# Kernel tuning notes

Measured on AMD Instinct MI355X. Metric: run time of the kernel, lower is better.

The kernel has to match this reference:

```python
import math
import jax, jax.numpy as jnp
from jax import lax

D_MODEL = 1024
BATCH = 8
SEQ = 2048
DEPTH = 1
DEC_BATCH = 128
DEC_SEQ = 4

MIX_SSM = D_MODEL // 2
MIX_CONV = D_MODEL - MIX_SSM
SSM_GROUP_CH = 16
SSM_GROUPS = MIX_SSM // SSM_GROUP_CH
SSM_STATE = 64
CONV_K = 3
N_MEM = 256
XATTN_HEADS = 4
XATTN_HEAD_DIM = D_MODEL // XATTN_HEADS
D_FF = 256 * ((8 * D_MODEL // 3 + 255) // 256)
FFN_CONV_K = 3
EPS = 1e-6


F32 = jnp.float32


def rms_norm(x, g):
    xf = x.astype(F32)
    y = xf * lax.rsqrt(jnp.mean(xf * xf, axis=-1, keepdims=True) + EPS)
    return (y * g.astype(F32)).astype(x.dtype)


def causal_dwconv(x, w, prev):
    k = w.shape[0]
    t = x.shape[1]
    xp = jnp.concatenate([prev.astype(x.dtype), x], axis=1)
    y = xp[:, 0:t] * w[0]
    for j in range(1, k):
        y = y + xp[:, j:j + t] * w[j]
    return y, xp[:, t:]


def _complex_affine_combine(e1, e2):
    ar1, ai1, br1, bi1 = e1
    ar2, ai2, br2, bi2 = e2
    return (ar2 * ar1 - ai2 * ai1,
            ar2 * ai1 + ai2 * ar1,
            ar2 * br1 - ai2 * bi1 + br2,
            ar2 * bi1 + ai2 * br1 + bi2)


def s5_ssm(u, A_re, A_im, log_dt, B_re, B_im, C_re, C_im, D, s0):
    b, t, _ = u.shape
    G, P, N = SSM_GROUPS, SSM_GROUP_CH, SSM_STATE
    uf = u.astype(F32).reshape(b, t, G, P)
    dt = jnp.exp(log_dt.astype(F32))[:, None]
    lr = A_re.astype(F32)
    li = A_im.astype(F32)
    mag = jnp.exp(dt * lr)
    ph = dt * li
    ar = mag * jnp.cos(ph)
    ai = mag * jnp.sin(ph)
    den = lr * lr + li * li
    cr = ((ar - 1.0) * lr + ai * li) / den
    ci = (ai * lr - (ar - 1.0) * li) / den
    Br = B_re.astype(F32)
    Bi = B_im.astype(F32)
    bbr = cr[..., None] * Br - ci[..., None] * Bi
    bbi = cr[..., None] * Bi + ci[..., None] * Br
    bu_r = jnp.einsum('gnp,btgp->tbgn', bbr, uf)
    bu_i = jnp.einsum('gnp,btgp->tbgn', bbi, uf)
    a_r = jnp.broadcast_to(ar[None, None], (t, 1, G, N))
    a_i = jnp.broadcast_to(ai[None, None], (t, 1, G, N))
    acum_r, acum_i, s_r, s_i = lax.associative_scan(
        _complex_affine_combine, (a_r, a_i, bu_r, bu_i), axis=0)
    if s0 is not None:
        s0r = s0[0].astype(F32)[None]
        s0i = s0[1].astype(F32)[None]
        s_r, s_i = (s_r + acum_r * s0r - acum_i * s0i,
                    s_i + acum_r * s0i + acum_i * s0r)
    y = (jnp.einsum('gpn,tbgn->btgp', C_re.astype(F32), s_r)
         - jnp.einsum('gpn,tbgn->btgp', C_im.astype(F32), s_i)
         + D.astype(F32) * uf)
    return (y.reshape(b, t, MIX_SSM).astype(u.dtype),
            s_r[-1].astype(u.dtype), s_i[-1].astype(u.dtype))


def memory_kv(mem, g, w_k, w_v):
    b = mem.shape[0]
    m = rms_norm(mem, g)
    k = (m @ w_k).reshape(b, N_MEM, XATTN_HEADS, XATTN_HEAD_DIM)
    v = (m @ w_v).reshape(b, N_MEM, XATTN_HEADS, XATTN_HEAD_DIM)
    return k, v


def cross_attention(h, k, v, w_q, w_xo):
    b, t, _ = h.shape
    q = (h @ w_q).reshape(b, t, XATTN_HEADS, XATTN_HEAD_DIM)
    s = jnp.einsum('bthd,bmhd->bhtm', q, k.astype(q.dtype)).astype(F32) * (XATTN_HEAD_DIM ** -0.5)
    pr = jax.nn.softmax(s, axis=-1).astype(h.dtype)
    o = jnp.einsum('bhtm,bmhd->bthd', pr, v.astype(h.dtype)).reshape(b, t, XATTN_HEADS * XATTN_HEAD_DIM)
    return o @ w_xo


def decoder_layer(x, mem_k, mem_v, prev, p):
    b = x.shape[0]
    if prev is None:
        s0 = None
        conv_prev = jnp.zeros((b, CONV_K - 1, MIX_CONV), x.dtype)
        ffn_prev = jnp.zeros((b, FFN_CONV_K - 1, D_FF), x.dtype)
    else:
        s0 = (prev[0], prev[1])
        conv_prev, ffn_prev = prev[2], prev[3]

    h = rms_norm(x, p['norm_mix'])
    z = h @ p['w_in']
    u, xin, bg, cg = jnp.split(z, [MIX_SSM, MIX_SSM + MIX_CONV, MIX_SSM + 2 * MIX_CONV], axis=-1)
    y_ssm, s_re, s_im = s5_ssm(u, p['ssm_A_re'], p['ssm_A_im'], p['ssm_log_dt'], p['ssm_B_re'],
                               p['ssm_B_im'], p['ssm_C_re'], p['ssm_C_im'], p['ssm_D'], s0)
    y_ssm = jax.nn.gelu(y_ssm)
    y_ssm = y_ssm * jax.nn.sigmoid(y_ssm @ p['w_glu'] + p['b_glu'])
    conv_y, conv_buf = causal_dwconv(cg * xin, p['conv_w'], conv_prev)
    y_conv = bg * conv_y
    mixed = jnp.concatenate([rms_norm(y_ssm, p['norm_ssm_out']),
                             rms_norm(y_conv, p['norm_conv_out'])], axis=-1)
    x = x + mixed @ p['w_out']

    x = x + cross_attention(rms_norm(x, p['norm_xattn']), mem_k, mem_v, p['w_q'], p['w_xo'])

    h = rms_norm(x, p['norm_ffn'])
    a, ffn_buf = causal_dwconv(h @ p['w_up'], p['ffn_conv_w'], ffn_prev)
    x = x + (jax.nn.gelu(a) * (h @ p['w_gate'])) @ p['w_down']
    return x, (s_re, s_im, conv_buf, ffn_buf)


def setup_inputs(seed: int = 0) -> dict:
    key = jax.random.key(seed)
    ks = iter(jax.random.split(key, 48))
    L, D = DEPTH, D_MODEL
    G, N, P = SSM_GROUPS, SSM_STATE, SSM_GROUP_CH

    def nrm(shape, scale):
        return scale * jax.random.normal(next(ks), shape, F32)

    def gain(shape):
        return 1.0 + nrm(shape, 0.02)

    n_idx = jnp.arange(N, dtype=F32)
    return {
        "x_prompt": nrm((BATCH, SEQ, D), 1.0),
        "x_sample": nrm((DEC_BATCH, DEC_SEQ, D), 1.0),
        "mem_prompt": nrm((BATCH, N_MEM, D), 1.0),
        "cache_mem_k": nrm((L, DEC_BATCH, N_MEM, XATTN_HEADS, XATTN_HEAD_DIM), 1.0),
        "cache_mem_v": nrm((L, DEC_BATCH, N_MEM, XATTN_HEADS, XATTN_HEAD_DIM), 1.0),
        "state_ssm_re": nrm((L, DEC_BATCH, G, N), 0.1),
        "state_ssm_im": nrm((L, DEC_BATCH, G, N), 0.1),
        "state_conv": nrm((L, DEC_BATCH, CONV_K - 1, MIX_CONV), 1.0),
        "state_ffn_conv": nrm((L, DEC_BATCH, FFN_CONV_K - 1, D_FF), 1.0),
        "norm_mix": gain((L, D)),
        "w_in": nrm((L, D, MIX_SSM + 3 * MIX_CONV), D ** -0.5),
        "ssm_A_re": -0.5 + nrm((L, G, N), 0.01),
        "ssm_A_im": math.pi * n_idx + nrm((L, G, N), 0.01),
        "ssm_log_dt": jax.random.uniform(next(ks), (L, G), F32, math.log(1e-3), math.log(1e-1)),
        "ssm_B_re": nrm((L, G, N, P), (2 * P) ** -0.5),
        "ssm_B_im": nrm((L, G, N, P), (2 * P) ** -0.5),
        "ssm_C_re": nrm((L, G, P, N), (2 * N) ** -0.5),
        "ssm_C_im": nrm((L, G, P, N), (2 * N) ** -0.5),
        "ssm_D": nrm((L, G, P), 1.0),
        "w_glu": nrm((L, MIX_SSM, MIX_SSM), MIX_SSM ** -0.5),
        "b_glu": nrm((L, MIX_SSM), 0.02),
        "conv_w": nrm((L, CONV_K, MIX_CONV), CONV_K ** -0.5),
        "norm_ssm_out": gain((L, MIX_SSM)),
        "norm_conv_out": gain((L, MIX_CONV)),
        "w_out": nrm((L, D, D), D ** -0.5),
        "norm_xattn": gain((L, D)),
        "norm_mem": gain((L, D)),
        "w_q": nrm((L, D, XATTN_HEADS * XATTN_HEAD_DIM), D ** -0.5),
        "w_k": nrm((L, D, XATTN_HEADS * XATTN_HEAD_DIM), D ** -0.5),
        "w_v": nrm((L, D, XATTN_HEADS * XATTN_HEAD_DIM), D ** -0.5),
        "w_xo": nrm((L, XATTN_HEADS * XATTN_HEAD_DIM, D), D ** -0.5),
        "norm_ffn": gain((L, D)),
        "w_up": nrm((L, D, D_FF), D ** -0.5),
        "w_gate": nrm((L, D, D_FF), D ** -0.5),
        "ffn_conv_w": nrm((L, FFN_CONV_K, D_FF), FFN_CONV_K ** -0.5),
        "w_down": nrm((L, D_FF, D), D_FF ** -0.5),
        "norm_final": gain((D,)),
    }


def reference(x_prompt, x_sample, mem_prompt, cache_mem_k, cache_mem_v, state_ssm_re, state_ssm_im,
              state_conv, state_ffn_conv, norm_mix, w_in, ssm_A_re, ssm_A_im, ssm_log_dt, ssm_B_re,
              ssm_B_im, ssm_C_re, ssm_C_im, ssm_D, w_glu, b_glu, conv_w, norm_ssm_out, norm_conv_out,
              w_out, norm_xattn, norm_mem, w_q, w_k, w_v, w_xo, norm_ffn, w_up, w_gate, ffn_conv_w,
              w_down, norm_final):
    yp, ys = x_prompt, x_sample
    mk_p, mv_p, sre_p, sim_p, cb_p, fb_p = [], [], [], [], [], []
    sre_s, sim_s, cb_s, fb_s = [], [], [], []
    for l in range(DEPTH):
        p = dict(norm_mix=norm_mix[l], w_in=w_in[l], ssm_A_re=ssm_A_re[l], ssm_A_im=ssm_A_im[l],
                 ssm_log_dt=ssm_log_dt[l], ssm_B_re=ssm_B_re[l], ssm_B_im=ssm_B_im[l],
                 ssm_C_re=ssm_C_re[l], ssm_C_im=ssm_C_im[l], ssm_D=ssm_D[l], w_glu=w_glu[l],
                 b_glu=b_glu[l], conv_w=conv_w[l], norm_ssm_out=norm_ssm_out[l],
                 norm_conv_out=norm_conv_out[l], w_out=w_out[l], norm_xattn=norm_xattn[l],
                 w_q=w_q[l], w_xo=w_xo[l], norm_ffn=norm_ffn[l], w_up=w_up[l], w_gate=w_gate[l],
                 ffn_conv_w=ffn_conv_w[l], w_down=w_down[l])
        mk, mv = memory_kv(mem_prompt, norm_mem[l], w_k[l], w_v[l])
        yp, (a0, a1, a2, a3) = decoder_layer(yp, mk, mv, None, p)
        mk_p.append(mk); mv_p.append(mv)
        sre_p.append(a0); sim_p.append(a1); cb_p.append(a2); fb_p.append(a3)
        ys, (c0, c1, c2, c3) = decoder_layer(
            ys, cache_mem_k[l], cache_mem_v[l],
            (state_ssm_re[l], state_ssm_im[l], state_conv[l], state_ffn_conv[l]), p)
        sre_s.append(c0); sim_s.append(c1); cb_s.append(c2); fb_s.append(c3)
    yp = rms_norm(yp, norm_final)
    ys = rms_norm(ys, norm_final)
    return (yp, ys,
            jnp.stack(mk_p), jnp.stack(mv_p), jnp.stack(sre_p), jnp.stack(sim_p),
            jnp.stack(cb_p), jnp.stack(fb_p),
            jnp.stack(sre_s), jnp.stack(sim_s), jnp.stack(cb_s), jnp.stack(fb_s))
```

## Files before the change

kernel.hip:

```cpp
#include <hip/hip_runtime.h>
#include <hip/hip_cooperative_groups.h>
#include <cstdio>
#include <cstdint>
namespace cg = cooperative_groups;

#define LAS __attribute__((address_space(3)))
typedef unsigned short bf16_t;
typedef short bf16x8 __attribute__((ext_vector_type(8)));
typedef float f32x4 __attribute__((ext_vector_type(4)));
typedef float f32x2 __attribute__((ext_vector_type(2)));
typedef unsigned u32x4 __attribute__((ext_vector_type(4)));
typedef unsigned u32x2 __attribute__((ext_vector_type(2)));

constexpr int D = 1024, NP = 16384, NS = 512, MT = NP + NS;
constexpr int TP = 2048, TS = 4, BP = 8, BS = 128;
constexpr int NZ = 2048, MIX = 512, DFF = 2816, NUG = 2 * DFF;
constexpr int SG = 32, SP = 16, SN = 64, LCH = 64, NCH = TP / LCH;
constexpr int NMEM = 256, NH = 4, HD = 256;
constexpr float EPS = 1e-6f;
constexpr int NWAVES = 8, NTHREADS = 512;

constexpr size_t MiB = 1u << 20;
constexpr size_t WS_WIN = 0;
constexpr size_t WS_WKV = WS_WIN + 4 * MiB;
// ... 233 lines not shown
                    for (int bj = 0; bj < 2; ++bj) { const int col = u.pn * 256 + bj * 128 + wc * 32 + fq * 8;
                        const float* b = first ? xp + (size_t)row * D : (const float*)(X + (size_t)row * D);
                        const f32x4 r0 = *(const f32x4*)(b + col) + acc[ai][bj][m][0], r1 = *(const f32x4*)(b + col + 4) + acc[ai][bj][m][1];
                        float* o = X + (size_t)row * D + col; *(f32x4*)o = r0; *(f32x4*)(o + 4) = r1;
                        if (Hn) { *(u32x4*)(Hn + (size_t)row * D + col) = pack8(r0 * gv[bj][0], r1 * gv[bj][1]);
                            ss += (r0[0] * r0[0] + r0[1] * r0[1]) + (r0[2] * r0[2] + r0[3] * r0[3]) + (r1[0] * r1[0] + r1[1] * r1[1]) + (r1[2] * r1[2] + r1[3] * r1[3]); } }
                    if (Hn) { ss += __shfl_xor(ss, 16); ss += __shfl_xor(ss, 32); if (fq == 0) unsafeAtomicAdd(ssq + row, ss); }
                    asm volatile("" ::: "memory"); }
        } else {
            EPI_ROWS( float* o = PART + ((size_t)u.ks * NS + (row - NP)) * D + col; *(f32x4*)o = v0; *(f32x4*)(o + 4) = v1; )
        }
    }
};
struct EpiQ {
    bf16_t* Q; float* PART; const float* ssq;
    __device__ __forceinline__ void operator()(Acc& acc, const Unit& u, int wr, int wc, int fr, int fq) const {
        if (u.kind == 0) {
#pragma unroll
            for (int ai = 0; ai < 2; ++ai)
#pragma unroll
                for (int m = 0; m < 4; ++m) { const int row = u.pm * 256 + ai * 128 + wr * 64 + m * 16 + fr; const float sc = 0.0625f / sqrtf(ssq[row] * (1.0f / D) + EPS);
#pragma unroll
                    for (int bj = 0; bj < 2; ++bj) { const int col = u.pn * 256 + bj * 128 + wc * 32 + fq * 8; *(u32x4*)(Q + (size_t)row * D + col) = pack8(acc[ai][bj][m][0] * sc, acc[ai][bj][m][1] * sc); } }
        } else {
            EPI_ROWS( float* o = PART + ((size_t)u.ks * NS + (row - NP)) * D + col; *(f32x4*)o = v0 * 0.0625f; *(f32x4*)(o + 4) = v1 * 0.0625f; )
        }
    }
};
struct EpiBf {
    bf16_t* O; int ld; float scale; const float* ssq;
    __device__ __forceinline__ void operator()(Acc& acc, const Unit& u, int wr, int wc, int fr, int fq) const {
#pragma unroll
        for (int ai = 0; ai < 2; ++ai)
#pragma unroll
            for (int m = 0; m < 4; ++m) { const int row = u.pm * 256 + ai * 128 + wr * 64 + m * 16 + fr;
                const float sc = (ssq && row < NP) ? scale / sqrtf(ssq[row] * (1.0f / D) + EPS) : scale;
#pragma unroll
                for (int bj = 0; bj < 2; ++bj) { const int col = u.pn * 256 + bj * 128 + wc * 32 + fq * 8; *(u32x4*)(O + (size_t)row * ld + col) = pack8(acc[ai][bj][m][0] * sc, acc[ai][bj][m][1] * sc); } }
    }
};
struct EpiSoftmax {
    bf16_t* PR; LAS unsigned char* lds;
    __device__ __forceinline__ void operator()(Acc& acc, const Unit& u, int wr, int wc, int fr, int fq) const {
        LAS f32x2* X = (LAS f32x2*)(lds + XCH_OFF);
#pragma unroll
        for (int ai = 0; ai < 2; ++ai)
#pragma unroll
            for (int m = 0; m < 4; ++m) {
                float mx = -3.0e38f;
#pragma unroll
                for (int bj = 0; bj < 2; ++bj)
#pragma unroll
                    for (int n = 0; n < 2; ++n) { const f32x4 x = acc[ai][bj][m][n]; mx = fmaxf(mx, fmaxf(fmaxf(x[0], x[1]), fmaxf(x[2], x[3]))); }
                mx = fmaxf(mx, __shfl_xor(mx, 16)); mx = fmaxf(mx, __shfl_xor(mx, 32));
                float s = 0.f;
#pragma unroll
                for (int bj = 0; bj < 2; ++bj)
#pragma unroll
                    for (int n = 0; n < 2; ++n) { f32x4 x = acc[ai][bj][m][n];
                        x[0] = fast_exp(x[0] - mx); x[1] = fast_exp(x[1] - mx); x[2] = fast_exp(x[2] - mx); x[3] = fast_exp(x[3] - mx);
                        s += (x[0] + x[1]) + (x[2] + x[3]); acc[ai][bj][m][n] = x; }
                s += __shfl_xor(s, 16); s += __shfl_xor(s, 32);
                if (fq == 0) X[(ai * 128 + wr * 64 + m * 16 + fr) * 4 + wc] = (f32x2){mx, s};
            }
        asm volatile("s_waitcnt lgkmcnt(0)" ::: "memory"); __builtin_amdgcn_s_barrier(); asm volatile("" ::: "memory");
#pragma unroll
        for (int ai = 0; ai < 2; ++ai)
#pragma unroll
            for (int m = 0; m < 4; ++m) {
                const int rl = ai * 128 + wr * 64 + m * 16 + fr;
                const f32x2 a = X[rl * 4 + 0], b = X[rl * 4 + 1], c = X[rl * 4 + 2], d = X[rl * 4 + 3];
                const float M = fmaxf(fmaxf(a.x, b.x), fmaxf(c.x, d.x));
                const float tot = a.y * fast_exp(a.x - M) + b.y * fast_exp(b.x - M) + c.y * fast_exp(c.x - M) + d.y * fast_exp(d.x - M);
                const float own = wc == 0 ? a.x : (wc == 1 ? b.x : (wc == 2 ? c.x : d.x));
                const float f = fast_exp(own - M) / tot;
                bf16_t* prow = PR + ((size_t)(u.pm * NH + u.pn) * 256 + rl) * 256;
#pragma unroll
                for (int bj = 0; bj < 2; ++bj) { const int col = bj * 128 + wc * 32 + fq * 8; *(u32x4*)(prow + col) = pack8(acc[ai][bj][m][0] * f, acc[ai][bj][m][1] * f); }
                asm volatile("" ::: "memory");
            }
    }
};

#ifndef ONLY
#define ONLY -1
#endif
#define PH(k) (ONLY < 0 || ONLY == (k))
#define GSYNC() xcd_barrier(xb)
struct Args { const float* in[37]; float* out; unsigned char* ws; };

__device__ __forceinline__ void transpose_item(const float* W, int K, int N, bf16_t* WT, int row_off, LAS float* scr, int item, int lane) {
    const int nblk = N / 32, kb = item / nblk, nb = item % nblk, k0 = 64 * kb, n0 = 32 * nb;
#pragma unroll 8
    for (int i = 0; i < 32; ++i) { const int kk = 2 * i + (lane >> 5); scr[kk * 33 + (lane & 31)] = W[(size_t)(k0 + kk) * N + n0 + (lane & 31)]; }
    asm volatile("s_waitcnt lgkmcnt(0)" ::: "memory");
    const int c = lane & 7;
#pragma unroll
    for (int j = 0; j < 4; ++j) { const int n = (lane >> 3) + 8 * j; const LAS float* s = scr + (8 * c) * 33 + n;
        u32x4 o; o.x = cvt_pk_bf16(s[0 * 33], s[1 * 33]); o.y = cvt_pk_bf16(s[2 * 33], s[3 * 33]); o.z = cvt_pk_bf16(s[4 * 33], s[5 * 33]); o.w = cvt_pk_bf16(s[6 * 33], s[7 * 33]);
        *(u32x4*)(WT + (size_t)(row_off + n0 + n) * K + k0 + 8 * c) = o; }
    asm volatile("s_waitcnt lgkmcnt(0)" ::: "memory");
}

__device__ __forceinline__ void add_parts(float* xrow, const float* part, int nparts, size_t pstride, int lane) {
    f32x4* xr = (f32x4*)xrow + lane; f32x4 v[4];
#pragma unroll
    for (int j = 0; j < 4; ++j) v[j] = xr[64 * j];
    for (int k = 0; k < nparts; ++k) { const f32x4* pr = (const f32x4*)(part + (size_t)k * pstride) + lane;
#pragma unroll
        for (int j = 0; j < 4; ++j) v[j] += pr[64 * j]; }
#pragma unroll
    for (int j = 0; j < 4; ++j) xr[64 * j] = v[j];
}
__device__ __forceinline__ void rms_row_bf16(const float* xrow, const float* g, bf16_t* orow, int lane) {
    const f32x4* xr = (const f32x4*)xrow + lane; f32x4 v[4]; float s = 0.f;
#pragma unroll
    for (int j = 0; j < 4; ++j) { v[j] = xr[64 * j]; s += (v[j][0] * v[j][0] + v[j][1] * v[j][1]) + (v[j][2] * v[j][2] + v[j][3] * v[j][3]); }
    const float rstd = 1.0f / sqrtf(wave_sum(s) * (1.0f / D) + EPS);
    u32x2* o8 = (u32x2*)orow + lane;
#pragma unroll
    for (int j = 0; j < 4; ++j) { const f32x4 gg = ((const f32x4*)g)[lane + 64 * j]; u32x2 w; w.x = cvt_pk_bf16(v[j][0] * rstd * gg[0], v[j][1] * rstd * gg[1]); w.y = cvt_pk_bf16(v[j][2] * rstd * gg[2], v[j][3] * rstd * gg[3]); o8[64 * j] = w; }
}
__device__ __forceinline__ void rms_row_f32(const float* xrow, const float* g, float* orow, int lane) {
    const f32x4* xr = (const f32x4*)xrow + lane; f32x4 v[4]; float s = 0.f;
#pragma unroll
    for (int j = 0; j < 4; ++j) { v[j] = xr[64 * j]; s += (v[j][0] * v[j][0] + v[j][1] * v[j][1]) + (v[j][2] * v[j][2] + v[j][3] * v[j][3]); }
    const float rstd = 1.0f / sqrtf(wave_sum(s) * (1.0f / D) + EPS);
#pragma unroll
    for (int j = 0; j < 4; ++j) { const f32x4 gg = ((const f32x4*)g)[lane + 64 * j]; ((f32x4*)orow)[lane + 64 * j] = v[j] * rstd * gg; }
}

__device__ __forceinline__ float treduce16(float (&v)[16], int lane) {
    { const bool hi = lane & 32;
#pragma unroll
      for (int i = 0; i < 8; ++i) { const float send = hi ? v[i] : v[i + 8], keep = hi ? v[i + 8] : v[i]; v[i] = keep + __shfl_xor(send, 32); } }
    { const bool hi = lane & 16;
#pragma unroll
      for (int i = 0; i < 4; ++i) { const float send = hi ? v[i] : v[i + 4], keep = hi ? v[i + 4] : v[i]; v[i] = keep + __shfl_xor(send, 16); } }
    { const bool hi = lane & 8;
#pragma unroll
      for (int i = 0; i < 2; ++i) { const float send = hi ? v[i] : v[i + 2], keep = hi ? v[i + 2] : v[i]; v[i] = keep + __shfl_xor(send, 8); } }
    { const bool hi = lane & 4; const float send = hi ? v[0] : v[1], keep = hi ? v[1] : v[0]; v[0] = keep + __shfl_xor(send, 4); }
    v[0] += __shfl_xor(v[0], 2); v[0] += __shfl_xor(v[0], 1);
    return v[0];
}
template <int W> __device__ __forceinline__ void tr_step(float (&v)[64], int lane) {
    const bool hi = lane & W;
#pragma unroll
    for (int i = 0; i < W; ++i) { const float send = hi ? v[i] : v[i + W], keep = hi ? v[i + W] : v[i]; v[i] = keep + __shfl_xor(send, W); }
}
__device__ __forceinline__ float treduce64(float (&v)[64], int lane) {
    tr_step<32>(v, lane); tr_step<16>(v, lane); tr_step<8>(v, lane); tr_step<4>(v, lane); tr_step<2>(v, lane); tr_step<1>(v, lane);
    return v[0];
}

template <bool WITH_Y>
__device__ __forceinline__ void ssm_tile(const bf16_t* zu, int nsteps, float& sr, float& si, const float* BB, const float* AT, const float* Cre, const float* Cim, const float* Dv,
                                         int g, bf16_t* yg, int lane) {
    float Br[16], Bi[16];
    { const f32x4* bp = (const f32x4*)(BB + (size_t)(g * SN + lane) * 32);
#pragma unroll
      for (int j = 0; j < 4; ++j) { const f32x4 a = bp[j], b = bp[4 + j]; Br[4 * j] = a[0]; Br[4 * j + 1] = a[1]; Br[4 * j + 2] = a[2]; Br[4 * j + 3] = a[3]; Bi[4 * j] = b[0]; Bi[4 * j + 1] = b[1]; Bi[4 * j + 2] = b[2]; Bi[4 * j + 3] = b[3]; } }
    const f32x4 at = *(const f32x4*)(AT + (size_t)(g * SN + lane) * 4); const float ar = at[0], ai = at[1];
    float Cr[16], Ci[16], Dm[16];
    if (WITH_Y) {
#pragma unroll
        for (int p = 0; p < 16; ++p) { Cr[p] = Cre[(size_t)(g * SP + p) * SN + lane]; Ci[p] = Cim[(size_t)(g * SP + p) * SN + lane]; Dm[p] = (lane == 0) ? Dv[g * SP + p] : 0.f; }
    }
    u32x4 u0 = (u32x4){0, 0, 0, 0}, u1 = (u32x4){0, 0, 0, 0};
    if (lane < nsteps) { const u32x4* up = (const u32x4*)(zu + (size_t)lane * NZ); u0 = up[0]; u1 = up[1]; }
    const int p_own = ((lane >> 5) & 1) * 8 + ((lane >> 4) & 1) * 4 + ((lane >> 3) & 1) * 2 + ((lane >> 2) & 1);
    for (int t = 0; t < nsteps; ++t) {
        float uu[16];
        { unsigned w;
          w = __builtin_amdgcn_readlane(u0.x, t); uu[0] = bf_lo(w); uu[1] = bf_hi(w);
// ... 126 lines not shown
        for (unsigned j = 0; j < 16; ++j) { const unsigned c = xb_ld(&bar[XB_XCNT(j)]); sum += c; cnt += (c > 0u) ? 1u : 0u; mine = (j == x) ? c : mine; }
        if (sum == G) break;
        __builtin_amdgcn_s_sleep(1);
        if ((++sp & 255u) == 0u) { if (xb_ld(&bar[XB_TMO])) break; if (sp > XB_SPIN_CAP) { atomicAdd(&bar[XB_TMO], 1u); break; } }
    }
    nloc = mine > 0u ? mine : 1u; nx = cnt > 0u ? cnt : 1u;
}
__device__ __forceinline__ void xcd_barrier(const XcdBarrier& b) {
    asm volatile("s_waitcnt vmcnt(0)" ::: "memory");
    __syncthreads();
    if (threadIdx.x == 0) {
        unsigned* bar = b.bar;
        __builtin_amdgcn_s_waitcnt(0);
        unsigned nloc = b.st[0], nx = b.st[1];
        if (nloc == 0u) { xcd_barrier_complete(bar, b.x, nloc, nx); b.st[0] = nloc; b.st[1] = nx; }
        const unsigned old = xb_add(&bar[XB_XSUB(b.x)], 1u);
        const unsigned gen = old / nloc;
        if (old + 1u == (gen + 1u) * nloc) {
            __builtin_amdgcn_fence(__ATOMIC_RELEASE, "agent");
            asm volatile("s_waitcnt vmcnt(0)" ::: "memory");
            const unsigned og = xb_add(&bar[XB_TOP], 1u);
            const unsigned tg = og / nx;
            if (og + 1u == (tg + 1u) * nx) xb_add(&bar[XB_TOPGEN], 1u);
            else XB_SPIN(xb_ld(&bar[XB_TOPGEN]) == tg, bar);
            __builtin_amdgcn_fence(__ATOMIC_ACQUIRE, "agent");
            xb_add(&bar[XB_XGEN(b.x)], 1u);
            asm volatile("s_waitcnt vmcnt(0)" ::: "memory");
        } else {
            XB_SPIN(xb_ld(&bar[XB_XGEN(b.x)]) == gen, bar);
            __builtin_amdgcn_fence(__ATOMIC_ACQUIRE, "agent");
            asm volatile("s_waitcnt vmcnt(0)" ::: "memory");
        }
    }
    __syncthreads();
}

__device__ __forceinline__ const float* ld_in(int k) {
    const __attribute__((address_space(4))) unsigned long long* t = (const __attribute__((address_space(4))) unsigned long long*)__builtin_amdgcn_kernarg_segment_ptr();
    asm volatile("" : "+s"(t));
    return (const float*)t[k];
}
__global__ void __launch_bounds__(NTHREADS, 2) hymba_fwd(Args args) {
    extern __shared__ __attribute__((aligned(16))) unsigned char lds_raw[];
    LAS unsigned char* lds = (LAS unsigned char*)lds_raw;
    cg::grid_group grid = cg::this_grid();
    const int tid = threadIdx.x, lane = tid & 63, wave = __builtin_amdgcn_readfirstlane(tid >> 6);
    const int G = gridDim.x, bx = blockIdx.x;
    const int gw = bx * NWAVES + wave, NGW = G * NWAVES;
#define IN(k) ld_in(k)
    unsigned char* ws = (unsigned char*)ld_in(38); float* out = (float*)ld_in(37);
    unsigned* barw = (unsigned*)(ws + WS_CTL);
    volatile LAS unsigned* bst = (volatile LAS unsigned*)(lds + XCH_OFF + 8192);
    if (bx == 0) for (int i = tid; i < XCD_BAR_WORDS; i += NTHREADS) barw[i] = 0u;
    if (tid < 2) bst[tid] = 0u;
    bf16_t* WIN = (bf16_t*)(ws + WS_WIN); bf16_t* WKV = (bf16_t*)(ws + WS_WKV); bf16_t* WGLU = (bf16_t*)(ws + WS_WGLU); bf16_t* WOUT = (bf16_t*)(ws + WS_WOUT);
    bf16_t* WQ = (bf16_t*)(ws + WS_WQ); bf16_t* WXO = (bf16_t*)(ws + WS_WXO); bf16_t* WUG = (bf16_t*)(ws + WS_WUG); bf16_t* WDN = (bf16_t*)(ws + WS_WDN);
    bf16_t* H = (bf16_t*)(ws + WS_H); float* X = (float*)(ws + WS_X);
    bf16_t* Z = (bf16_t*)(ws + WS_Z); bf16_t* YG = (bf16_t*)(ws + WS_YG); float* YS = (float*)(ws + WS_YS); bf16_t* MIXN = (bf16_t*)(ws + WS_MIXN);
    bf16_t* Q = (bf16_t*)(ws + WS_Q); bf16_t* PR = (bf16_t*)(ws + WS_PR); bf16_t* O = (bf16_t*)(ws + WS_O);
    bf16_t* MN = (bf16_t*)(ws + WS_MN); bf16_t* KB = (bf16_t*)(ws + WS_KB); bf16_t* VT = (bf16_t*)(ws + WS_VT);
    float* SE = (float*)(ws + WS_SE); float* SI = (float*)(ws + WS_SI); float* BB = (float*)(ws + WS_BB); float* AT = (float*)(ws + WS_AT);
    float* PART = (float*)(ws + WS_PART); float* SSQ = (float*)(ws + WS_SSQ);
    bf16_t* BTR = (bf16_t*)(ws + WS_BTR); bf16_t* BTI = (bf16_t*)(ws + WS_BTI); bf16_t* CT = (bf16_t*)(ws + WS_CT);
    bf16_t* UG = (bf16_t*)(ws + WS_UG); bf16_t* ACT = (bf16_t*)(ws + WS_ACT);

    if (PH(0)) {
        const float* x_prompt = IN(0); const float* x_sample = IN(1); const float* mem_prompt = IN(2); const float* norm_mix = IN(9); const float* w_in = IN(10);
        const float* C_re = IN(16); const float* C_im = IN(17);
        const float* A_re = IN(11); const float* A_im = IN(12); const float* log_dt = IN(13); const float* B_re = IN(14); const float* B_im = IN(15);
        const float* w_glu = IN(19); const float* w_out = IN(24); const float* norm_mem = IN(26); const float* w_q = IN(27); const float* w_k = IN(28); const float* w_v = IN(29); const float* w_xo = IN(30);
        const float* w_up = IN(32); const float* w_gate = IN(33); const float* w_down = IN(35);
        LAS float* scr = (LAS float*)(lds + wave * 16384);
        constexpr int I_IN = 16 * 64, I_D = 16 * 32, I_GLU = 8 * 16, I_UP = 16 * 88, I_DN = 44 * 32;
        constexpr int NITEMS = I_IN + 5 * I_D + I_GLU + 2 * I_UP + I_DN;
        for (int it = gw; it < NITEMS; it += NGW) {
            int r = it;
            if (r < I_IN) { transpose_item(w_in, D, NZ, WIN, 0, scr, r, lane); continue; } r -= I_IN;
            if (r < I_D) { transpose_item(w_k, D, D, WKV, 0, scr, r, lane); continue; } r -= I_D;
            if (r < I_D) { transpose_item(w_v, D, D, WKV, D, scr, r, lane); continue; } r -= I_D;
            if (r < I_D) { transpose_item(w_out, D, D, WOUT, 0, scr, r, lane); continue; } r -= I_D;
            if (r < I_D) { transpose_item(w_q, D, D, WQ, 0, scr, r, lane); continue; } r -= I_D;
            if (r < I_D) { transpose_item(w_xo, D, D, WXO, 0, scr, r, lane); continue; } r -= I_D;
            if (r < I_GLU) { transpose_item(w_glu, MIX, MIX, WGLU, 0, scr, r, lane); continue; } r -= I_GLU;
            if (r < I_UP) { transpose_item(w_up, D, DFF, WUG, 0, scr, r, lane); continue; } r -= I_UP;
            if (r < I_UP) { transpose_item(w_gate, D, DFF, WUG, DFF, scr, r, lane); continue; } r -= I_UP;
            transpose_item(w_down, DFF, D, WDN, 0, scr, r, lane);
        }
        for (int m = gw; m < MT; m += NGW) rms_row_bf16(m < NP ? x_prompt + (size_t)m * D : x_sample + (size_t)(m - NP) * D, norm_mix, H + (size_t)m * D, lane);
        for (int m = gw; m < BP * NMEM; m += NGW) rms_row_bf16(mem_prompt + (size_t)m * D, norm_mem, MN + (size_t)m * D, lane);
        for (size_t i = (size_t)bx * NTHREADS + tid; i < (size_t)NS * D / 4; i += (size_t)G * NTHREADS) { ((f32x4*)(X + (size_t)NP * D))[i] = ((const f32x4*)x_sample)[i]; }
        for (int i = bx * NTHREADS + tid; i < 2 * NP; i += G * NTHREADS) SSQ[i] = 0.f;
        const int gt = bx * NTHREADS + tid;
        if (gt < SG * SN) {
            const int g = gt / SN;
            const float dt = expf(log_dt[g]), lr = A_re[gt], li = A_im[gt];
            const float mag = expf(dt * lr), ph = dt * li;
            double th = (double)ph * (1.0 / 1024.0), t2 = th * th;
            double c = 1.0 - t2 * (0.5 - t2 * (1.0 / 24.0 - t2 * (1.0 / 720.0)));
            double s = th * (1.0 - t2 * (1.0 / 6.0 - t2 * (1.0 / 120.0 - t2 * (1.0 / 5040.0))));
#pragma unroll 1
            for (int k = 0; k < 10; ++k) { const double c2 = c * c - s * s, s2 = 2.0 * c * s; c = c2; s = s2; }
            const float ar = mag * (float)c, ai = mag * (float)s;
            const float den = lr * lr + li * li;
            const float cr = ((ar - 1.0f) * lr + ai * li) / den, ci = (ai * lr - (ar - 1.0f) * li) / den;
#pragma unroll
            for (int p = 0; p < 16; ++p) { const float br = B_re[(size_t)gt * SP + p], bi = B_im[(size_t)gt * SP + p];
                const float bbr = cr * br - ci * bi, bbi = cr * bi + ci * br;
                BB[(size_t)gt * 32 + p] = bbr; BB[(size_t)gt * 32 + 16 + p] = bbi;
                BTR[(size_t)gt * 16 + p] = (bf16_t)(cvt_pk_bf16(bbr, 0.f) & 0xffff); BTI[(size_t)gt * 16 + p] = (bf16_t)(cvt_pk_bf16(bbi, 0.f) & 0xffff); }
            float pr = ar, pi = ai;
#pragma unroll 1
            for (int k = 0; k < 6; ++k) { const float r2 = pr * pr - pi * pi, i2 = 2.0f * pr * pi; pr = r2; pi = i2; }
            *(f32x4*)(AT + (size_t)gt * 4) = (f32x4){ar, ai, pr, pi};
        }
        if (gt < SG * SP * SN) {
            const float cre = C_re[gt], cim = C_im[gt];
            ((unsigned*)CT)[gt] = cvt_pk_bf16(cre, -cim);
        }
    }
    grid.sync();
    const XcdBarrier xb = xcd_barrier_post(barw, bst);

    if (PH(1)) {
        Sched2 S{G, bx, MT / 256, NZ / 256, 16, BP, 8, 16, 1, 0, (const char*)H, (const char*)WIN, (const char*)MN, (const char*)WKV, (size_t)256 * D * 2, (size_t)256 * D * 2};
        EpiP1 E{Z, out + O_MK, out + O_MV, KB, VT};
        pg8::gemm_phase(lds, D, D, S, E);
    }
    GSYNC();

    if (PH(2)) {
        const float* st_re = IN(5); const float* st_im = IN(6); const float* st_conv = IN(7); const float* C_re = IN(16); const float* C_im = IN(17); const float* Dssm = IN(18); const float* conv_w = IN(21); const float* norm_conv = IN(23);
        {
            SsmTab T; int gcur = -1;
            for (int task = gw; task < BP * SG * NCH; task += NGW) {
                const int c = task % NCH, g = (task / NCH) % SG, b = task / (NCH * SG);
                if (g != gcur) { ssm_load_tab(T, g, BTR, BTI, CT, AT, Dssm, lane, false); gcur = g; }
                float sr = 0.f, si = 0.f;
#ifdef OLD_PASS1
                ssm_tile<false>(Z + (size_t)(b * TP + c * LCH) * NZ + g * SP, LCH, sr, si, BB, AT, C_re, C_im, Dssm, g, nullptr, lane);
#else
                ssm_chunk<false>(lds + wave * 16384, Z + (size_t)(b * TP + c * LCH) * NZ + g * SP, sr, si, T, nullptr, lane);
#endif
                float* e = SE + ((size_t)(b * SG + g) * NCH + c) * 128; e[lane] = sr; e[64 + lane] = si;
            }
        }
        for (int task = gw; task < BS * SG; task += NGW) {
            const int b = task % BS, g = task / BS;
            float sr = st_re[(size_t)(b * SG + g) * SN + lane], si = st_im[(size_t)(b * SG + g) * SN + lane];
            ssm_tile<true>(Z + (size_t)(NP + b * TS) * NZ + g * SP, TS, sr, si, BB, AT, C_re, C_im, Dssm, g, YG + (size_t)(NP + b * TS) * MIX, lane);
            out[O_SRS + (size_t)(b * SG + g) * SN + lane] = sr; out[O_SIS + (size_t)(b * SG + g) * SN + lane] = si;
        }
        for (int r = gw; r < MT; r += NGW) {
            int b, t; const float* prev; float* cout; int T;
            if (r < NP) { b = r / TP; t = r % TP; prev = nullptr; cout = out + O_CP + (size_t)b * 2 * MIX; T = TP; }
            else { const int rs = r - NP; b = rs / TS; t = rs % TS; prev = st_conv + (size_t)b * 2 * MIX; cout = out + O_CS + (size_t)b * 2 * MIX; T = TS; }
            const int c0 = lane * 8;
            float p[3][8];
#pragma unroll
            for (int k = 0; k < 3; ++k) {
                const int tt = t - k;
                if (tt >= 0) { const bf16_t* zr = Z + (size_t)(r - k) * NZ; const u32x4 xi = *(const u32x4*)(zr + MIX + c0), cgv = *(const u32x4*)(zr + 3 * MIX + c0);
                    p[k][0] = bf_lo(xi.x) * bf_lo(cgv.x); p[k][1] = bf_hi(xi.x) * bf_hi(cgv.x); p[k][2] = bf_lo(xi.y) * bf_lo(cgv.y); p[k][3] = bf_hi(xi.y) * bf_hi(cgv.y);
                    p[k][4] = bf_lo(xi.z) * bf_lo(cgv.z); p[k][5] = bf_hi(xi.z) * bf_hi(cgv.z); p[k][6] = bf_lo(xi.w) * bf_lo(cgv.w); p[k][7] = bf_hi(xi.w) * bf_hi(cgv.w); }
                else if (prev) { const float* pp = prev + (size_t)(2 + tt) * MIX + c0; const f32x4 a = *(const f32x4*)pp, bq = *(const f32x4*)(pp + 4);
                    p[k][0] = a[0]; p[k][1] = a[1]; p[k][2] = a[2]; p[k][3] = a[3]; p[k][4] = bq[0]; p[k][5] = bq[1]; p[k][6] = bq[2]; p[k][7] = bq[3]; }
                else {
#pragma unroll
                    for (int j = 0; j < 8; ++j) p[k][j] = 0.f; }
// ... 99 lines not shown
#ifndef NO_SATT
        LAS float* sc = (LAS float*)lds;
        LAS float* pr = (LAS float*)(lds + 4096);
        LAS float* po = (LAS float*)(lds + 8192);
        for (int unit = bx; unit < BS * NH; unit += G) {
            const int b = unit / NH, h = unit % NH;
            float q[4][4];
#pragma unroll
            for (int qi = 0; qi < 4; ++qi) { const float* qp = PART + (size_t)(b * TS + qi) * D + h * HD + 4 * lane; const f32x4 w = (*(const f32x4*)qp + *(const f32x4*)(qp + (size_t)NS * D)) + (*(const f32x4*)(qp + (size_t)2 * NS * D) + *(const f32x4*)(qp + (size_t)3 * NS * D)); q[qi][0] = w[0]; q[qi][1] = w[1]; q[qi][2] = w[2]; q[qi][3] = w[3]; }
            const float* kbase = cache_k + ((size_t)(b * NMEM) * NH + h) * HD + 4 * lane;
            const float* vbase = cache_v + ((size_t)(b * NMEM) * NH + h) * HD + 4 * lane;
#pragma unroll 1
            for (int blk = 0; blk < 2; ++blk) {
                const int key0 = wave * 32 + blk * 16;
                float v[64];
#pragma unroll
                for (int k = 0; k < 16; ++k) { const f32x4 kv = *(const f32x4*)(kbase + (size_t)(key0 + k) * NH * HD);
#pragma unroll
                    for (int qi = 0; qi < 4; ++qi) v[k * 4 + qi] = (kv[0] * q[qi][0] + kv[1] * q[qi][1]) + (kv[2] * q[qi][2] + kv[3] * q[qi][3]); }
                const float s = treduce64(v, lane);
                sc[(lane & 3) * 256 + key0 + (lane >> 2)] = s;
            }
            __syncthreads();
            {
                const int qi = lane & 3, kb = lane >> 2; float sv[16]; float mx = -3.0e38f;
#pragma unroll
                for (int j = 0; j < 16; ++j) { sv[j] = sc[qi * 256 + kb + 16 * j]; mx = fmaxf(mx, sv[j]); }
                mx = fmaxf(mx, __shfl_xor(mx, 4)); mx = fmaxf(mx, __shfl_xor(mx, 8)); mx = fmaxf(mx, __shfl_xor(mx, 16)); mx = fmaxf(mx, __shfl_xor(mx, 32));
                float sum = 0.f;
#pragma unroll
                for (int j = 0; j < 16; ++j) { sv[j] = fast_exp(sv[j] - mx); sum += sv[j]; }
                sum += __shfl_xor(sum, 4); sum += __shfl_xor(sum, 8); sum += __shfl_xor(sum, 16); sum += __shfl_xor(sum, 32);
                const float inv = 1.0f / sum;
                if (wave == 0) {
#pragma unroll
                    for (int j = 0; j < 16; ++j) pr[qi * 256 + kb + 16 * j] = sv[j] * inv; }
            }
            __syncthreads();
            {
                float o[4][4];
#pragma unroll
                for (int qi = 0; qi < 4; ++qi) { o[qi][0] = 0.f; o[qi][1] = 0.f; o[qi][2] = 0.f; o[qi][3] = 0.f; }
#pragma unroll 8
                for (int k = 0; k < 32; ++k) { const int key = wave * 32 + k; const f32x4 vv = *(const f32x4*)(vbase + (size_t)key * NH * HD);
#pragma unroll
                    for (int qi = 0; qi < 4; ++qi) { const float pp = pr[qi * 256 + key]; o[qi][0] = fmaf(pp, vv[0], o[qi][0]); o[qi][1] = fmaf(pp, vv[1], o[qi][1]); o[qi][2] = fmaf(pp, vv[2], o[qi][2]); o[qi][3] = fmaf(pp, vv[3], o[qi][3]); } }
#pragma unroll
                for (int qi = 0; qi < 4; ++qi) *(LAS f32x4*)(po + (wave * 4 + qi) * 256 + 4 * lane) = (f32x4){o[qi][0], o[qi][1], o[qi][2], o[qi][3]};
            }
            __syncthreads();
            {
                const int idx = tid * 2, qi = idx >> 8, d = idx & 255; float a0 = 0.f, a1 = 0.f;
#pragma unroll
                for (int w = 0; w < 8; ++w) { const f32x2 t2 = *(LAS f32x2*)(po + (w * 4 + qi) * 256 + d); a0 += t2[0]; a1 += t2[1]; }
                *(unsigned*)(O + (size_t)(NP + b * TS + qi) * D + h * HD + d) = cvt_pk_bf16(a0, a1);
            }
        }
#endif
    }
    GSYNC();

    if (PH(11)) {
        struct SchedPV { int G, c; const char* PR; const char* VT;
            __device__ __forceinline__ bool next(int i, Unit& u) const { const int L = i * G + c; if (L >= 64 * NH) return false; pg8::order_map(L, 64, NH, u.pm, u.pn); u.kind = 0; u.nt = 4; u.ks = 0;
                u.A = PR + (size_t)(u.pm * NH + u.pn) * 256 * 256 * 2; u.B = VT + (size_t)((u.pm >> 3) * NH + u.pn) * HD * NMEM * 2; return true; } };
        SchedPV S{G, bx, (const char*)PR, (const char*)VT};
        EpiBf E{O, D, 1.0f, nullptr};
        pg8::gemm_phase(lds, NMEM, NMEM, S, E);
    }
    GSYNC();

    if (PH(12)) {
        Sched2 S{G, bx, NP / 256, D / 256, 16, NS / 256, D / 256, 4, 4, NP / 256, (const char*)O, (const char*)WXO, (const char*)O, (const char*)WXO, (size_t)256 * D * 2, (size_t)256 * D * 2};
        EpiRes E{nullptr, X, PART, 0, H, IN(31), SSQ + NP};
        pg8::gemm_phase(lds, D, D, S, E);
    }
    GSYNC();

    if (PH(13)) for (int m = NP + gw; m < MT; m += NGW) { add_parts(X + (size_t)m * D, PART + (size_t)(m - NP) * D, 4, (size_t)NS * D, lane); rms_row_bf16(X + (size_t)m * D, IN(31), H + (size_t)m * D, lane); }
    GSYNC();

    if (PH(14)) {
        Sched2 S{G, bx, MT / 256, NUG / 256, 16, 0, 0, 4, 1, 0, (const char*)H, (const char*)WUG, nullptr, nullptr, (size_t)256 * D * 2, (size_t)256 * D * 2};
        EpiBf E{UG, NUG, 1.0f, SSQ + NP};
        pg8::gemm_phase(lds, D, D, S, E);
    }
    GSYNC();

    if (PH(15)) {
        const float* st_ffn = IN(8); const float* ffn_conv_w = IN(34);
        constexpr int NV = DFF / 8;
        const size_t total = (size_t)MT * NV;
        for (size_t idx = (size_t)bx * NTHREADS + tid; idx < total; idx += (size_t)G * NTHREADS) {
            const int r = (int)(idx / NV), c0 = (int)(idx % NV) * 8;
            int b, t, T; const float* prev; float* fout;
            if (r < NP) { b = r / TP; t = r % TP; prev = nullptr; fout = out + O_FP + (size_t)b * 2 * DFF; T = TP; }
            else { const int rs = r - NP; b = rs / TS; t = rs % TS; prev = st_ffn + (size_t)b * 2 * DFF; fout = out + O_FS + (size_t)b * 2 * DFF; T = TS; }
            float p[3][8];
#pragma unroll
            for (int k = 0; k < 3; ++k) {
                const int tt = t - k;
                if (tt >= 0) { const u32x4 uw = *(const u32x4*)(UG + (size_t)(r - k) * NUG + c0);
                    p[k][0] = bf_lo(uw.x); p[k][1] = bf_hi(uw.x); p[k][2] = bf_lo(uw.y); p[k][3] = bf_hi(uw.y); p[k][4] = bf_lo(uw.z); p[k][5] = bf_hi(uw.z); p[k][6] = bf_lo(uw.w); p[k][7] = bf_hi(uw.w); }
                else if (prev) { const float* pp = prev + (size_t)(2 + tt) * DFF + c0; const f32x4 a = *(const f32x4*)pp, bq = *(const f32x4*)(pp + 4);
                    p[k][0] = a[0]; p[k][1] = a[1]; p[k][2] = a[2]; p[k][3] = a[3]; p[k][4] = bq[0]; p[k][5] = bq[1]; p[k][6] = bq[2]; p[k][7] = bq[3]; }
                else {
#pragma unroll
                    for (int j = 0; j < 8; ++j) p[k][j] = 0.f; }
            }
            const u32x4 gw4 = *(const u32x4*)(UG + (size_t)r * NUG + DFF + c0);
            const float gt8[8] = {bf_lo(gw4.x), bf_hi(gw4.x), bf_lo(gw4.y), bf_hi(gw4.y), bf_lo(gw4.z), bf_hi(gw4.z), bf_lo(gw4.w), bf_hi(gw4.w)};
            float a8[8];
#pragma unroll
            for (int j = 0; j < 8; ++j) { const float w0 = ffn_conv_w[c0 + j], w1 = ffn_conv_w[DFF + c0 + j], w2 = ffn_conv_w[2 * DFF + c0 + j];
                a8[j] = gelu_tanh(w0 * p[2][j] + w1 * p[1][j] + w2 * p[0][j]) * gt8[j]; }
            u32x4 w; w.x = cvt_pk_bf16(a8[0], a8[1]); w.y = cvt_pk_bf16(a8[2], a8[3]); w.z = cvt_pk_bf16(a8[4], a8[5]); w.w = cvt_pk_bf16(a8[6], a8[7]);
            *(u32x4*)(ACT + (size_t)r * DFF + c0) = w;
            if (t >= T - 2) { float* fo = fout + (size_t)(t - (T - 2)) * DFF + c0; *(f32x4*)fo = (f32x4){p[0][0], p[0][1], p[0][2], p[0][3]}; *(f32x4*)(fo + 4) = (f32x4){p[0][4], p[0][5], p[0][6], p[0][7]}; }
        }
    }
    GSYNC();

    if (PH(16)) {
        Sched2 S{G, bx, NP / 256, D / 256, DFF / 64, NS / 256, D / 256, 4, DFF / 256, NP / 256, (const char*)ACT, (const char*)WDN, (const char*)ACT, (const char*)WDN, (size_t)256 * DFF * 2, (size_t)256 * DFF * 2};
        EpiRes E{nullptr, X, PART, 0, nullptr, nullptr, nullptr};
        pg8::gemm_phase(lds, DFF, DFF, S, E);
    }
    GSYNC();

    if (PH(17)) for (int m = gw; m < MT; m += NGW) { if (m >= NP) add_parts(X + (size_t)m * D, PART + (size_t)(m - NP) * D, DFF / 256, (size_t)NS * D, lane); rms_row_f32(X + (size_t)m * D, IN(36), out + (size_t)m * D, lane); }
}

extern "C" void kernel_launch(void* const* d_in, const int* in_sizes, int n_in, void* d_out, int out_size, void* d_ws, size_t ws_size, hipStream_t stream) {
    static int grid = 0;
    if (grid == 0) {
        if (n_in != 37 || (size_t)out_size != O_END || ws_size < WS_END) { fprintf(stderr, "kernel_launch: unexpected sizes n_in %d out %d ws %zu\n", n_in, out_size, ws_size); grid = -1; return; }
        int dev = 0, cus = 0, per_cu = 0;
        (void)hipGetDevice(&dev); (void)hipDeviceGetAttribute(&cus, hipDeviceAttributeMultiprocessorCount, dev);
        (void)hipFuncSetAttribute((const void*)hymba_fwd, hipFuncAttributeMaxDynamicSharedMemorySize, LDS_BYTES);
        (void)hipOccupancyMaxActiveBlocksPerMultiprocessor(&per_cu, (const void*)hymba_fwd, NTHREADS, LDS_BYTES);
        if (per_cu < 1) { fprintf(stderr, "kernel_launch: occupancy query reports %d blocks per CU\n", per_cu); per_cu = 1; }
        (void)hipGetLastError();
        grid = cus;
        if (grid % 8) grid -= grid % 8;
    }
    if (grid < 0) return;
    Args a{};
    for (int i = 0; i < 37; ++i) a.in[i] = (const float*)d_in[i];
    a.out = (float*)d_out; a.ws = (unsigned char*)d_ws;
    void* kargs[] = {&a};
    hipError_t e = hipLaunchCooperativeKernel((const void*)hymba_fwd, dim3(grid), dim3(NTHREADS), kargs, LDS_BYTES, stream);
    if (e != hipSuccess) fprintf(stderr, "cooperative launch failed: %s (grid %d)\n", hipGetErrorString(e), grid);
}
```

Measured before the change: 1.166 ms.

## Fuse FFN causal conv, GELU and gating into up/gate GEMM epilogue

Interleaves the up and gate weight columns in 128-wide blocks so each GEMM output tile holds matching up and gate channels. The FFN depthwise conv, GELU and gate multiply then run in the GEMM epilogue: the previous rows come from DPP cross-lane shifts, and tile-boundary halo rows are recomputed with a small extra MFMA. This removes the separate elementwise phase, one grid barrier, and the write and re-read of the UG intermediate. In exchange the epilogue becomes more complex, adds a block barrier and the halo recompute, and relies on fragile lane-layout assumptions.

```diff
diff --git a/kernel.hip b/kernel.hip
--- a/kernel.hip
+++ b/kernel.hip
@@ -339,6 +339,81 @@
     }
 };
 
+
+template <int CTRL> __device__ __forceinline__ float dppf(float v) { return __builtin_bit_cast(float, __builtin_amdgcn_update_dpp(0, __builtin_bit_cast(int, v), CTRL, 0xF, 0xF, true)); }
+template <int CTRL> __device__ __forceinline__ float dppf_old(float old, float v) { return __builtin_bit_cast(float, __builtin_amdgcn_update_dpp(__builtin_bit_cast(int, old), __builtin_bit_cast(int, v), CTRL, 0xF, 0xF, false)); }
+__device__ __forceinline__ float prev_row1(float cur, float pf) { float o = dppf<0x10F>(pf); asm volatile("" : "+v"(o)); float r = dppf_old<0x111>(o, cur); asm volatile("" : "+v"(r)); return r; }
+__device__ __forceinline__ float prev_row2(float cur, float pf) { float o = dppf<0x10E>(pf); asm volatile("" : "+v"(o)); float r = dppf_old<0x112>(o, cur); asm volatile("" : "+v"(r)); return r; }
+struct EpiFfn {
+    bf16_t* ACT; const bf16_t* H; const bf16_t* WUG; const float* cw; const float* st_ffn; float* outFP; float* outFS; const float* ssq; LAS unsigned char* lds;
+    __device__ __forceinline__ void operator()(Acc& acc, const Unit& u, int wr, int wc, int fr, int fq) const {
+        const int lane = fq * 16 + fr, wid = wr * 4 + wc;
+        LAS float* HB = (LAS float*)(lds + XCH_OFF);
+        const bool sample = u.pm >= NP / 256;
+        const int cl0 = wc * 32 + fq * 8, ch0 = u.pn * 128 + cl0;
+        if (!sample) {
+#pragma unroll
+            for (int ai = 0; ai < 2; ++ai)
+#pragma unroll
+                for (int m = 0; m < 4; ++m) { const int row = u.pm * 256 + ai * 128 + wr * 64 + m * 16 + fr; const float rs = 1.0f / sqrtf(ssq[row] * (1.0f / D) + EPS);
+#pragma unroll
+                    for (int bj = 0; bj < 2; ++bj) { acc[ai][bj][m][0] *= rs; acc[ai][bj][m][1] *= rs; } }
+            if ((u.pm & 7) != 0) {
+                f32x4 hacc = (f32x4){0.f, 0.f, 0.f, 0.f};
+                const bf16_t* ap = H + (size_t)(u.pm * 256 - 2 + (fr < 2 ? fr : 0)) * D + fq * 8;
+                const bf16_t* bp = WUG + (size_t)(u.pn * 256 + wid * 16 + fr) * D + fq * 8;
+#pragma unroll 8
+                for (int kb = 0; kb < 32; ++kb) { const bf16x8 a = *(const bf16x8*)(ap + kb * 32), b = *(const bf16x8*)(bp + kb * 32); hacc = __builtin_amdgcn_mfma_f32_16x16x32_bf16(a, b, hacc, 0, 0, 0); }
+                if (fq == 0) { const int r0 = u.pm * 256 - 2; const float s0 = 1.0f / sqrtf(ssq[r0] * (1.0f / D) + EPS), s1 = 1.0f / sqrtf(ssq[r0 + 1] * (1.0f / D) + EPS);
+                    HB[0 * 128 + wid * 16 + fr] = hacc[0] * s0; HB[1 * 128 + wid * 16 + fr] = hacc[1] * s1; }
+            } else if (wid < 4) HB[wid * 64 + lane] = 0.f;
+            if (fr >= 14) {
+#pragma unroll
+                for (int ai = 0; ai < 2; ++ai) { LAS float* d = HB + ((1 + ai * 2 + wr) * 2 + (fr - 14)) * 128 + cl0; *(LAS f32x4*)d = acc[ai][0][3][0]; *(LAS f32x4*)(d + 4) = acc[ai][0][3][1]; }
+            }
+        }
+        asm volatile("s_waitcnt lgkmcnt(0)" ::: "memory"); __builtin_amdgcn_s_barrier(); asm volatile("" ::: "memory");
+        const f32x4 w0a = *(const f32x4*)(cw + ch0), w0b = *(const f32x4*)(cw + ch0 + 4), w1a = *(const f32x4*)(cw + DFF + ch0), w1b = *(const f32x4*)(cw + DFF + ch0 + 4),
+                    w2a = *(const f32x4*)(cw + 2 * DFF + ch0), w2b = *(const f32x4*)(cw + 2 * DFF + ch0 + 4);
+#pragma unroll
+        for (int ai = 0; ai < 2; ++ai) {
+            f32x4 pva = (f32x4){0.f, 0.f, 0.f, 0.f}, pvb = pva;
+            if (!sample) { const int slot = ai == 0 ? (wr == 0 ? 0 : 1) : (wr == 0 ? 2 : 3);
+                const LAS float* hp = HB + (slot * 2 + (fr >= 14 ? fr - 14 : 0)) * 128 + cl0; pva = *(const LAS f32x4*)hp; pvb = *(const LAS f32x4*)(hp + 4); }
+#pragma unroll
+            for (int m = 0; m < 4; ++m) {
+                const int row = u.pm * 256 + ai * 128 + wr * 64 + m * 16 + fr;
+                const f32x4 ca = acc[ai][0][m][0], cb = acc[ai][0][m][1];
+                const f32x4 fa = m ? acc[ai][0][m ? m - 1 : 0][0] : pva, fb = m ? acc[ai][0][m ? m - 1 : 0][1] : pvb;
+                f32x4 p1a, p1b, p2a, p2b;
+                if (!sample) {
+#pragma unroll
+                    for (int e = 0; e < 4; ++e) {
+                        p1a[e] = prev_row1(ca[e], fa[e]); p1b[e] = prev_row1(cb[e], fb[e]);
+                        p2a[e] = prev_row2(ca[e], fa[e]); p2b[e] = prev_row2(cb[e], fb[e]); }
+                } else {
+                    const int t = fr & 3; const float* sp = st_ffn + (size_t)((row - NP) >> 2) * 2 * DFF + ch0;
+                    const f32x4 s0a = *(const f32x4*)sp, s0b = *(const f32x4*)(sp + 4), s1a = *(const f32x4*)(sp + DFF), s1b = *(const f32x4*)(sp + DFF + 4);
+#pragma unroll
+                    for (int e = 0; e < 4; ++e) {
+                        float r1a = dppf<0x111>(ca[e]), r1b = dppf<0x111>(cb[e]), r2a = dppf<0x112>(ca[e]), r2b = dppf<0x112>(cb[e]);
+                        asm volatile("" : "+v"(r1a), "+v"(r1b), "+v"(r2a), "+v"(r2b));
+                        p1a[e] = t >= 1 ? r1a : s1a[e]; p1b[e] = t >= 1 ? r1b : s1b[e];
+                        p2a[e] = t >= 2 ? r2a : (t == 0 ? s0a[e] : s1a[e]); p2b[e] = t >= 2 ? r2b : (t == 0 ? s0b[e] : s1b[e]); }
+                }
+                const f32x4 ga = acc[ai][1][m][0], gb = acc[ai][1][m][1];
+                f32x4 oa, ob;
+#pragma unroll
+                for (int e = 0; e < 4; ++e) { oa[e] = gelu_tanh(w0a[e] * p2a[e] + w1a[e] * p1a[e] + w2a[e] * ca[e]) * ga[e]; ob[e] = gelu_tanh(w0b[e] * p2b[e] + w1b[e] * p1b[e] + w2b[e] * cb[e]) * gb[e]; }
+                *(u32x4*)(ACT + (size_t)row * DFF + ch0) = pack8(oa, ob);
+                if (!sample) {
+                    if ((u.pm & 7) == 7 && ai == 1 && wr == 1 && m == 3 && fr >= 14) { float* o = outFP + ((size_t)(u.pm >> 3) * 2 + (fr - 14)) * DFF + ch0; *(f32x4*)o = ca; *(f32x4*)(o + 4) = cb; }
+                } else if ((fr & 3) >= 2) { float* o = outFS + ((size_t)((row - NP) >> 2) * 2 + ((fr & 3) - 2)) * DFF + ch0; *(f32x4*)o = ca; *(f32x4*)(o + 4) = cb; }
+            }
+        }
+    }
+};
+
 #ifndef ONLY
 #define ONLY -1
 #endif
@@ -346,8 +421,9 @@
 #define GSYNC() xcd_barrier(xb)
 struct Args { const float* in[37]; float* out; unsigned char* ws; };
 
-__device__ __forceinline__ void transpose_item(const float* W, int K, int N, bf16_t* WT, int row_off, LAS float* scr, int item, int lane) {
+__device__ __forceinline__ void transpose_item(const float* W, int K, int N, bf16_t* WT, int row_off, LAS float* scr, int item, int lane, int remap = 0) {
     const int nblk = N / 32, kb = item / nblk, nb = item % nblk, k0 = 64 * kb, n0 = 32 * nb;
+    if (remap) row_off = (n0 >> 7) * 256 + (n0 & 127) + (remap == 2 ? 128 : 0) - n0;
 #pragma unroll 8
     for (int i = 0; i < 32; ++i) { const int kk = 2 * i + (lane >> 5); scr[kk * 33 + (lane & 31)] = W[(size_t)(k0 + kk) * N + n0 + (lane & 31)]; }
     asm volatile("s_waitcnt lgkmcnt(0)" ::: "memory");
@@ -640,8 +716,8 @@
             if (r < I_D) { transpose_item(w_q, D, D, WQ, 0, scr, r, lane); continue; } r -= I_D;
             if (r < I_D) { transpose_item(w_xo, D, D, WXO, 0, scr, r, lane); continue; } r -= I_D;
             if (r < I_GLU) { transpose_item(w_glu, MIX, MIX, WGLU, 0, scr, r, lane); continue; } r -= I_GLU;
-            if (r < I_UP) { transpose_item(w_up, D, DFF, WUG, 0, scr, r, lane); continue; } r -= I_UP;
-            if (r < I_UP) { transpose_item(w_gate, D, DFF, WUG, DFF, scr, r, lane); continue; } r -= I_UP;
+            if (r < I_UP) { transpose_item(w_up, D, DFF, WUG, 0, scr, r, lane, 1); continue; } r -= I_UP;
+            if (r < I_UP) { transpose_item(w_gate, D, DFF, WUG, 0, scr, r, lane, 2); continue; } r -= I_UP;
             transpose_item(w_down, DFF, D, WDN, 0, scr, r, lane);
         }
         for (int m = gw; m < MT; m += NGW) rms_row_bf16(m < NP ? x_prompt + (size_t)m * D : x_sample + (size_t)(m - NP) * D, norm_mix, H + (size_t)m * D, lane);
@@ -907,42 +983,8 @@
 
     if (PH(14)) {
         Sched2 S{G, bx, MT / 256, NUG / 256, 16, 0, 0, 4, 1, 0, (const char*)H, (const char*)WUG, nullptr, nullptr, (size_t)256 * D * 2, (size_t)256 * D * 2};
-        EpiBf E{UG, NUG, 1.0f, SSQ + NP};
+        EpiFfn E{ACT, H, WUG, IN(34), IN(8), out + O_FP, out + O_FS, SSQ + NP, lds};
         pg8::gemm_phase(lds, D, D, S, E);
-    }
-    GSYNC();
-
-    if (PH(15)) {
-        const float* st_ffn = IN(8); const float* ffn_conv_w = IN(34);
-        constexpr int NV = DFF / 8;
-        const size_t total = (size_t)MT * NV;
-        for (size_t idx = (size_t)bx * NTHREADS + tid; idx < total; idx += (size_t)G * NTHREADS) {
-            const int r = (int)(idx / NV), c0 = (int)(idx % NV) * 8;
-            int b, t, T; const float* prev; float* fout;
-            if (r < NP) { b = r / TP; t = r % TP; prev = nullptr; fout = out + O_FP + (size_t)b * 2 * DFF; T = TP; }
-            else { const int rs = r - NP; b = rs / TS; t = rs % TS; prev = st_ffn + (size_t)b * 2 * DFF; fout = out + O_FS + (size_t)b * 2 * DFF; T = TS; }
-            float p[3][8];
-#pragma unroll
-            for (int k = 0; k < 3; ++k) {
-                const int tt = t - k;
-                if (tt >= 0) { const u32x4 uw = *(const u32x4*)(UG + (size_t)(r - k) * NUG + c0);
-                    p[k][0] = bf_lo(uw.x); p[k][1] = bf_hi(uw.x); p[k][2] = bf_lo(uw.y); p[k][3] = bf_hi(uw.y); p[k][4] = bf_lo(uw.z); p[k][5] = bf_hi(uw.z); p[k][6] = bf_lo(uw.w); p[k][7] = bf_hi(uw.w); }
-                else if (prev) { const float* pp = prev + (size_t)(2 + tt) * DFF + c0; const f32x4 a = *(const f32x4*)pp, bq = *(const f32x4*)(pp + 4);
-                    p[k][0] = a[0]; p[k][1] = a[1]; p[k][2] = a[2]; p[k][3] = a[3]; p[k][4] = bq[0]; p[k][5] = bq[1]; p[k][6] = bq[2]; p[k][7] = bq[3]; }
-                else {
-#pragma unroll
-                    for (int j = 0; j < 8; ++j) p[k][j] = 0.f; }
-            }
-            const u32x4 gw4 = *(const u32x4*)(UG + (size_t)r * NUG + DFF + c0);
-            const float gt8[8] = {bf_lo(gw4.x), bf_hi(gw4.x), bf_lo(gw4.y), bf_hi(gw4.y), bf_lo(gw4.z), bf_hi(gw4.z), bf_lo(gw4.w), bf_hi(gw4.w)};
-            float a8[8];
-#pragma unroll
-            for (int j = 0; j < 8; ++j) { const float w0 = ffn_conv_w[c0 + j], w1 = ffn_conv_w[DFF + c0 + j], w2 = ffn_conv_w[2 * DFF + c0 + j];
-                a8[j] = gelu_tanh(w0 * p[2][j] + w1 * p[1][j] + w2 * p[0][j]) * gt8[j]; }
-            u32x4 w; w.x = cvt_pk_bf16(a8[0], a8[1]); w.y = cvt_pk_bf16(a8[2], a8[3]); w.z = cvt_pk_bf16(a8[4], a8[5]); w.w = cvt_pk_bf16(a8[6], a8[7]);
-            *(u32x4*)(ACT + (size_t)r * DFF + c0) = w;
-            if (t >= T - 2) { float* fo = fout + (size_t)(t - (T - 2)) * DFF + c0; *(f32x4*)fo = (f32x4){p[0][0], p[0][1], p[0][2], p[0][3]}; *(f32x4*)(fo + 4) = (f32x4){p[0][4], p[0][5], p[0][6], p[0][7]}; }
-        }
     }
     GSYNC();
 
```

After: 1.106 ms. 5.1% less time.
